# Optimization experiments

Measured on AMD Instinct MI355X. Metric: run time of the kernel, lower is better.

Reference implementation:

```python
"""Hybrid chunk-causal streaming-encoder block (DEPTH layers).

Inputs:  x   (BATCH, SEQ, D_MODEL) float32 residual stream
         mem (BATCH, N_MEM, D_MODEL) float32 fixed memory tokens
         plus all learned parameters (see setup_inputs).
Output:  (BATCH, SEQ, D_MODEL)

Per layer (pre-RMSNorm, plain residual adds):
  x += 1/2 * SwiGLU(norm(x))
  h = norm(x); one combined input projection h @ w_in, columns split into
      HGRN2 [q | f | i | g], RG-LRU [x-branch | gelu-gate], branch gates [gate_A | gate_B]
  y_A = HGRN2 gated linear recurrence (state expansion, chunkwise form) -> D_MODEL
  y_B = causal depthwise conv(4) -> RG-LRU (associative scan) * gelu gate -> D_MODEL
  x += (sigmoid(gate_A) * y_A + sigmoid(gate_B) * y_B) @ w_out
  x += CrossAttention(norm(x), norm(mem))   (4 heads, 256 memory tokens)
  x += 1/2 * SwiGLU(norm(x))
final RMSNorm.
"""
import jax, jax.numpy as jnp
from jax import lax

D_MODEL = 2048
BATCH = 8
SEQ = 4096
DEPTH = 1

CHUNK = 64
N_MEM = 256
HG_WIDTH = D_MODEL // 2
HG_KDIM = 128
HG_HEADS = HG_WIDTH // HG_KDIM
HG_VDIM = HG_WIDTH // HG_HEADS
LRU_WIDTH = D_MODEL // 2
LRU_BLOCKS = 8
LRU_BLOCK = LRU_WIDTH // LRU_BLOCKS
CONV_WIDTH = 4
LRU_C = 8.0
XA_HEADS = 4
XA_HEAD_DIM = D_MODEL // XA_HEADS
D_FF = 256 * ((8 * D_MODEL // 3 + 255) // 256)
N_BRANCH = 2
IN_COLS = 4 * HG_WIDTH + 2 * LRU_WIDTH + N_BRANCH * D_MODEL
EPS = 1e-6


def rms_norm(x, g):
    xf = x.astype(jnp.float32)
    y = xf * lax.rsqrt(jnp.mean(xf * xf, axis=-1, keepdims=True) + EPS)
    return (y * g.astype(jnp.float32)).astype(x.dtype)


def swiglu(h, w_up, w_down):
    gate, up = jnp.split(h @ w_up, 2, axis=-1)
    return (jax.nn.silu(gate) * up) @ w_down


def hgrn2_chunked(q, f_logit, v, lb):
    '''HGRN2 recurrence per head: S_t = diag(f_t) S_{t-1} + (1 - f_t) outer v_t, o_t = S_t^T q_t.
    q, f_logit: (B,S,H,K); v: (B,S,H,V); lb: (H,K) lower bound of the forget gate.
    Chunkwise form: inter-chunk via carried state, intra-chunk via masked decayed scores.'''
    B, S, H, K = q.shape
    V = v.shape[-1]
    nc = S // CHUNK
    qf = jax.nn.silu(q.astype(jnp.float32))
    f = lb + (1.0 - lb) * jax.nn.sigmoid(f_logit.astype(jnp.float32))
    log_f = jnp.log(f)
    k = 1.0 - f
    vf = v.astype(jnp.float32)

    def to_chunks(t):
        return t.reshape(B, nc, CHUNK, H, t.shape[-1]).transpose(1, 0, 3, 2, 4)

    tri = jnp.tril(jnp.ones((CHUNK, CHUNK), dtype=bool))

    def step(state, inp):
        qc, kc, vc, gc = inp
        b = jnp.cumsum(gc, axis=2)
        o_inter = jnp.einsum('bhtk,bhkv->bhtv', qc * jnp.exp(b), state)
        rel = b[:, :, :, None, :] - b[:, :, None, :, :]
        decay = jnp.where(tri[None, None, :, :, None], jnp.exp(jnp.minimum(rel, 0.0)), 0.0)
        scores = jnp.einsum('bhtk,bhsk,bhtsk->bhts', qc, kc, decay)
        o_intra = jnp.einsum('bhts,bhsv->bhtv', scores, vc)
        b_last = b[:, :, -1, :]
        k_dec = kc * jnp.exp(b_last[:, :, None, :] - b)
        state = jnp.exp(b_last)[..., None] * state + jnp.einsum('bhsk,bhsv->bhkv', k_dec, vc)
        return state, o_inter + o_intra

    state0 = jnp.zeros((B, H, K, V), jnp.float32)
    _, o = lax.scan(step, state0, (to_chunks(qf), to_chunks(k), to_chunks(vf), to_chunks(log_f)))
    return o.transpose(1, 0, 3, 2, 4).reshape(B, S, H, V)


def rglru_branch(xb, gate, conv_w, conv_b, wa, ba, wx, bx, lam):
    '''Griffin recurrent branch: causal depthwise conv -> RG-LRU, times gelu gate. xb, gate: (B,S,W).'''
    B, S, W = xb.shape
    xp = jnp.pad(xb, ((0, 0), (CONV_WIDTH - 1, 0), (0, 0)))
    xc = conv_b
    for j in range(CONV_WIDTH):
        xc = xc + xp[:, CONV_WIDTH - 1 - j:CONV_WIDTH - 1 - j + S, :] * conv_w[j]
    blocks = xc.reshape(B, S, LRU_BLOCKS, LRU_BLOCK)
    r = jax.nn.sigmoid((jnp.einsum('bsnh,nhk->bsnk', blocks, wa).reshape(B, S, W) + ba).astype(jnp.float32))
    i = jax.nn.sigmoid((jnp.einsum('bsnh,nhk->bsnk', blocks, wx).reshape(B, S, W) + bx).astype(jnp.float32))
    log_a = LRU_C * r * jax.nn.log_sigmoid(lam.astype(jnp.float32))
    a = jnp.exp(log_a)
    mult = jnp.sqrt(-jnp.expm1(2.0 * log_a))
    mult = jnp.where((jnp.arange(S) == 0)[None, :, None], 1.0, mult)
    u = xc.astype(jnp.float32) * i * mult

    def combine(c1, c2):
        a1, b1 = c1
        a2, b2 = c2
        return (a1 * a2, a2 * b1 + b2)

    _, h = lax.associative_scan(combine, (a, u), axis=1)
    return (h * jax.nn.gelu(gate.astype(jnp.float32))).astype(xb.dtype)


def cross_attention(h, m, wq, wkv, wo):
    B, S, D = h.shape
    M = m.shape[1]
    q = (h @ wq).reshape(B, S, XA_HEADS, XA_HEAD_DIM)
    k, v = jnp.split(m @ wkv, 2, axis=-1)
    k = k.reshape(B, M, XA_HEADS, XA_HEAD_DIM)
    v = v.reshape(B, M, XA_HEADS, XA_HEAD_DIM)
    s = jnp.einsum('bshd,bmhd->bhsm', q, k).astype(jnp.float32) * (XA_HEAD_DIM ** -0.5)
    p = jax.nn.softmax(s, axis=-1).astype(v.dtype)
    o = jnp.einsum('bhsm,bmhd->bshd', p, v).reshape(B, S, D)
    return o @ wo


def setup_inputs(seed: int = 0) -> dict:
    key = jax.random.key(seed)
    ks = jax.random.split(key, 32)
    f32 = jnp.float32

    def nrm(k, shape, fan_in):
        return jax.random.normal(k, shape, f32) * (fan_in ** -0.5)

    def gain(k, shape):
        return 1.0 + 0.05 * jax.random.normal(k, shape, f32)

    def bias(k, shape):
        return 0.01 * jax.random.normal(k, shape, f32)

    u = jax.random.uniform(ks[16], (DEPTH, LRU_WIDTH), f32, minval=0.9, maxval=0.999)
    p = u ** (1.0 / LRU_C)
    lam = jnp.log(p) - jnp.log1p(-p)
    return {
        'x': jax.random.normal(ks[0], (BATCH, SEQ, D_MODEL), f32),
        'mem': jax.random.normal(ks[1], (BATCH, N_MEM, D_MODEL), f32),
        'ffn1_norm': gain(ks[2], (DEPTH, D_MODEL)),
        'ffn1_w_up': nrm(ks[3], (DEPTH, D_MODEL, 2 * D_FF), D_MODEL),
        'ffn1_w_down': nrm(ks[4], (DEPTH, D_FF, D_MODEL), D_FF),
        'mix_norm': gain(ks[5], (DEPTH, D_MODEL)),
        'w_in': nrm(ks[6], (DEPTH, D_MODEL, IN_COLS), D_MODEL),
        'b_gate': bias(ks[7], (DEPTH, N_BRANCH, D_MODEL)),
        'hgrn_lb_logits': 0.5 * jax.random.normal(ks[8], (DEPTH + 1, HG_WIDTH), f32),
        'hgrn_norm': gain(ks[9], (DEPTH, HG_WIDTH)),
        'conv_w': 0.5 * jax.random.normal(ks[10], (DEPTH, CONV_WIDTH, LRU_WIDTH), f32),
        'conv_b': bias(ks[11], (DEPTH, LRU_WIDTH)),
        'lru_wa': nrm(ks[12], (DEPTH, LRU_BLOCKS, LRU_BLOCK, LRU_BLOCK), LRU_BLOCK),
        'lru_ba': bias(ks[13], (DEPTH, LRU_WIDTH)),
        'lru_wx': nrm(ks[14], (DEPTH, LRU_BLOCKS, LRU_BLOCK, LRU_BLOCK), LRU_BLOCK),
        'lru_bx': bias(ks[15], (DEPTH, LRU_WIDTH)),
        'lru_lambda': lam,
        'w_branch_a': nrm(ks[17], (DEPTH, HG_WIDTH, D_MODEL), HG_WIDTH),
        'w_branch_b': nrm(ks[18], (DEPTH, LRU_WIDTH, D_MODEL), LRU_WIDTH),
        'w_out': nrm(ks[19], (DEPTH, D_MODEL, D_MODEL), D_MODEL),
        'xattn_norm': gain(ks[20], (DEPTH, D_MODEL)),
        'mem_norm': gain(ks[21], (DEPTH, D_MODEL)),
        'xattn_wq': nrm(ks[22], (DEPTH, D_MODEL, D_MODEL), D_MODEL),
        'xattn_wkv': nrm(ks[23], (DEPTH, D_MODEL, 2 * D_MODEL), D_MODEL),
        'xattn_wo': nrm(ks[24], (DEPTH, D_MODEL, D_MODEL), D_MODEL),
        'ffn2_norm': gain(ks[25], (DEPTH, D_MODEL)),
        'ffn2_w_up': nrm(ks[26], (DEPTH, D_MODEL, 2 * D_FF), D_MODEL),
        'ffn2_w_down': nrm(ks[27], (DEPTH, D_FF, D_MODEL), D_FF),
        'final_norm': gain(ks[28], (D_MODEL,)),
    }


def reference(x, mem, ffn1_norm, ffn1_w_up, ffn1_w_down, mix_norm, w_in, b_gate,
              hgrn_lb_logits, hgrn_norm, conv_w, conv_b, lru_wa, lru_ba, lru_wx, lru_bx,
              lru_lambda, w_branch_a, w_branch_b, w_out, xattn_norm, mem_norm, xattn_wq,
              xattn_wkv, xattn_wo, ffn2_norm, ffn2_w_up, ffn2_w_down, final_norm):
    B, S, D = x.shape
    lb_table = jnp.cumsum(jax.nn.softmax(hgrn_lb_logits.astype(jnp.float32), axis=0), axis=0)
    splits = [HG_WIDTH, 2 * HG_WIDTH, 3 * HG_WIDTH, 4 * HG_WIDTH,
              4 * HG_WIDTH + LRU_WIDTH, 4 * HG_WIDTH + 2 * LRU_WIDTH]
    for l in range(DEPTH):
        x = x + 0.5 * swiglu(rms_norm(x, ffn1_norm[l]), ffn1_w_up[l], ffn1_w_down[l])

        h = rms_norm(x, mix_norm[l])
        proj = h @ w_in[l]
        q_a, f_a, i_a, g_a, x_b, gate_b, gates = jnp.split(proj, splits, axis=-1)

        lb = lb_table[l].reshape(HG_HEADS, HG_KDIM)
        o_a = hgrn2_chunked(q_a.reshape(B, S, HG_HEADS, HG_KDIM),
                            f_a.reshape(B, S, HG_HEADS, HG_KDIM),
                            i_a.reshape(B, S, HG_HEADS, HG_VDIM), lb)
        o_a = rms_norm(o_a, hgrn_norm[l].reshape(HG_HEADS, HG_VDIM))
        y_a = (o_a.reshape(B, S, HG_WIDTH) * jax.nn.silu(g_a.astype(jnp.float32))).astype(x.dtype)

        y_b = rglru_branch(x_b, gate_b, conv_w[l], conv_b[l], lru_wa[l], lru_ba[l],
                           lru_wx[l], lru_bx[l], lru_lambda[l])

        g = jax.nn.sigmoid(gates.reshape(B, S, N_BRANCH, D) + b_gate[l])
        merged = g[:, :, 0, :] * (y_a @ w_branch_a[l]) + g[:, :, 1, :] * (y_b @ w_branch_b[l])
        x = x + merged @ w_out[l]

        x = x + cross_attention(rms_norm(x, xattn_norm[l]), rms_norm(mem, mem_norm[l]),
                                xattn_wq[l], xattn_wkv[l], xattn_wo[l])

        x = x + 0.5 * swiglu(rms_norm(x, ffn2_norm[l]), ffn2_w_up[l], ffn2_w_down[l])
    return rms_norm(x, final_norm)
```

## Files before the change

kernel.hip:

```cpp
#ifndef DBG_YB_SCALE
#define DBG_YB_SCALE 1.f
#endif
#include <hip/hip_runtime.h>
#include <hip/hip_cooperative_groups.h>
#include <cstdio>
#include <cstdint>
namespace cg = cooperative_groups;

#define LAS __attribute__((address_space(3)))
typedef unsigned short bf16_t;
typedef short bf16x8 __attribute__((ext_vector_type(8)));
typedef float f32x4 __attribute__((ext_vector_type(4)));
typedef unsigned u32x4 __attribute__((ext_vector_type(4)));
typedef unsigned u32x2 __attribute__((ext_vector_type(2)));

constexpr int T = 32768, D = 2048, DFF = 5632, NBATCH = 8, SEQ = 4096, HW = 1024, NMEM = 256, XH = 4, XD = 512;
constexpr float EPS = 1e-6f;
constexpr int NTHREADS = 512;
constexpr int STAGE_BYTES = 131072, LDS_BYTES = STAGE_BYTES + 16384;

constexpr size_t MiB = 1ull << 20;
constexpr size_t WS_CTL = 0;
constexpr size_t WS_W = 1 * MiB;
constexpr size_t E_WUP1 = 0, E_WDN1 = E_WUP1 + 23068672ull, E_WIN = E_WDN1 + 11534336ull, E_WAB = E_WIN + 20971520ull, E_WOUT = E_WAB + 4194304ull,
// ... 3 lines not shown
constexpr size_t WS_XN = 222 * MiB;
constexpr size_t WS_YAB = 350 * MiB;
constexpr size_t WS_BIG = 478 * MiB;
constexpr size_t WS_HB = WS_BIG;
constexpr size_t WS_QS = WS_BIG, WS_KK = WS_BIG + 64 * MiB, WS_VV = WS_BIG + 128 * MiB, WS_GS = WS_BIG + 192 * MiB, WS_XB = WS_BIG + 256 * MiB,
                 WS_GB = WS_BIG + 320 * MiB, WS_LF = WS_BIG + 384 * MiB;
constexpr size_t WS_GAB = WS_BIG + 256 * MiB;
constexpr size_t WS_MG = WS_BIG;
constexpr size_t WS_Q = WS_BIG + 128 * MiB;
constexpr size_t WS_P = WS_BIG + 256 * MiB;
constexpr size_t WS_O = WS_BIG + 320 * MiB;
constexpr size_t WS_KMAT = WS_BIG + 512 * MiB;
constexpr size_t WS_VT = WS_BIG + 520 * MiB;
constexpr size_t WS_MEMN = WS_BIG + 528 * MiB;
constexpr size_t WS_END = WS_BIG + 536 * MiB;
static_assert(WS_END <= 1024 * MiB, "workspace");

typedef float f32x2_c __attribute__((ext_vector_type(2)));
typedef __bf16 bf16x2_c __attribute__((ext_vector_type(2)));
__device__ __forceinline__ unsigned cvt_pk_bf16(float lo, float hi) { f32x2_c v = {lo, hi}; bf16x2_c r = __builtin_convertvector(v, bf16x2_c); return __builtin_bit_cast(unsigned, r); }
__device__ __forceinline__ bf16_t f2bf(float f) { return (bf16_t)(cvt_pk_bf16(f, 0.f) & 0xffffu); }
__device__ __forceinline__ float bf2f(bf16_t b) { return __uint_as_float(((unsigned)b) << 16); }
__device__ __forceinline__ float bflo(unsigned w) { return __uint_as_float(w << 16); }
__device__ __forceinline__ float bfhi(unsigned w) { return __uint_as_float(w & 0xffff0000u); }
__device__ __forceinline__ float sigm(float x) { return __builtin_amdgcn_rcpf(1.f + __expf(-x)); }
__device__ __forceinline__ float siluf(float x) { return x * sigm(x); }
__device__ __forceinline__ float gelu_tanh(float x) { return x * sigm(1.5957691216f * (x + 0.044715f * x * x * x)); }
__device__ __forceinline__ float wave_sum(float v) {
#pragma unroll
    for (int o = 1; o < 64; o <<= 1) v += __shfl_xor(v, o);
    return v;
}
#define LDS_WAIT() asm volatile("s_waitcnt lgkmcnt(0)" ::: "memory")

namespace pg8 {
constexpr int BM = 256, BK = 64, HALF = 128, HTB = HALF * BK * 2, NXCD = 8, WGM = 8;
__host__ __device__ __forceinline__ int lds_byte(int r, int c) { const int st = (r >> 4) * 2 + (c >> 5), rr = r & 15, cc = c & 31, ob = rr * 64 + cc * 2; return st * 1024 + (ob ^ (((ob >> 9) & 1) << 5)); }
__host__ __device__ __forceinline__ void stage_rc(int b, int& R, int& C) { const int st = b / 1024, sb = b % 1024, swz = sb ^ (((sb >> 9) & 1) << 5); R = (st >> 1) * 16 + swz / 64; C = (st & 1) * 32 + (swz % 64) / 2; }
__host__ __device__ __forceinline__ int perm32(int rho) { const int n = rho >> 4, i = rho & 15; return 8 * (i >> 2) + 4 * n + (i & 3); }

struct Unit { int pm, pn; size_t aoff, boff, ooff; };

struct StdOrder {
    int nM, nN, nwg, G, c; size_t ta, tb, ldc; int ocols;
    __device__ void init(int M, int N, int G_, int c_, int lda, int ldb, int ldc_, int ocols_) { nM = M / BM; nN = N / BM; nwg = nM * nN; G = G_; c = c_; ta = (size_t)BM * lda * 2; tb = (size_t)BM * ldb * 2; ldc = (size_t)ldc_; ocols = ocols_; }
    __device__ bool next(int i, Unit& u) const {
        const long L = (long)i * G + c; if (L >= nwg) return false;
        int wgid = (int)L; { const int q = nwg / NXCD, r = nwg % NXCD, xcd = wgid % NXCD, off = wgid / NXCD; wgid = (xcd < r ? xcd * (q + 1) : r * (q + 1) + (xcd - r) * q) + off; }
        const int nig = WGM * nN, gid = wgid / nig, fm = gid * WGM, gsz = (nM - fm) < WGM ? (nM - fm) : WGM;
        u.pm = fm + ((wgid % nig) % gsz); u.pn = (wgid % nig) / gsz;
        u.aoff = (size_t)u.pm * ta; u.boff = (size_t)u.pn * tb; u.ooff = (size_t)u.pm * BM * ldc + (size_t)u.pn * ocols; return true;
    }
};
struct ScoreOrder {
    int G, c;
    __device__ bool next(int i, Unit& u) const {
        const int L = i * G + c; if (L >= NBATCH * XH * 16) return false;
        const int qt = L & 15, h = (L >> 4) & 3, b = L >> 6;
        u.pm = L; u.pn = 0;
        u.aoff = ((size_t)(b * SEQ + qt * 256) * D + (size_t)h * XD) * 2; u.boff = ((size_t)(b * NMEM) * D + (size_t)h * XD) * 2; u.ooff = (size_t)L * 65536; return true;
    }
};
struct PvOrder {
    int G, c;
    __device__ bool next(int i, Unit& u) const {
        const int L = i * G + c; if (L >= NBATCH * XH * 16 * 2) return false;
        const int nh = L & 1, U = L >> 1, qt = U & 15, h = (U >> 4) & 3, b = U >> 6;
        u.pm = U; u.pn = nh;
        u.aoff = (size_t)U * 65536 * 2; u.boff = ((size_t)(h * XD + nh * 256) * D + (size_t)b * NMEM) * 2;
        u.ooff = (size_t)(b * SEQ + qt * 256) * D + (size_t)(h * XD + nh * 256); return true;
    }
};

template <class Epi, class Sched, bool ALIGN_EPI = true, bool SP2 = true>
__device__ __forceinline__ void gemm_phase(LAS unsigned char* lds, const bf16_t* Ag, const bf16_t* Btg, const int K, const int lda, const int ldb, const Sched& S, const Epi& E) {
    const int tid = threadIdx.x, wid = __builtin_amdgcn_readfirstlane(tid >> 6), lane = tid & 63, wr = wid >> 2, wc = wid & 3, fr = lane & 15, fq = lane >> 4;
    const int nt = K / BK;
    unsigned voffA[2], voffB[2];
#pragma unroll
    for (int i = 0; i < 2; ++i) { int R, C; stage_rc(tid * 16 + i * 8192, R, C); const int Rb = Epi::PERM ? ((R & ~31) + perm32(R & 31)) : R;
        voffA[i] = (unsigned)(R * lda + C) * 2u; voffB[i] = (unsigned)(Rb * ldb + C) * 2u; }
    const size_t kstep = (size_t)(BK * 2);
    const size_t hstepA = (size_t)HALF * lda * 2, hstepB = (size_t)HALF * ldb * 2;
    const unsigned ldsw = (unsigned)wid * 1024u;
    const int aoff = lds_byte(wr * 64 + fr, fq * 8), boff = lds_byte(wc * 32 + fr, fq * 8);
#define PG8_SA(b, h) (((b) * 2 + (h)) * HTB)
#define PG8_SB(b, h) ((4 + (b) * 2 + (h)) * HTB)
#define PG8_STAGE(bufoff, gbase, voff) do { _Pragma("unroll") for (int _i = 0; _i < 2; ++_i) \
        __builtin_amdgcn_global_load_lds((const unsigned*)((const char*)(gbase) + (voff)[_i]), (LAS unsigned*)(lds + (bufoff) + ldsw + _i * 8192), 16, 0, 0); } while (0)
#define PG8_LDA(dst, b, h) do { _Pragma("unroll") for (int m = 0; m < 4; ++m) _Pragma("unroll") for (int k = 0; k < 2; ++k) dst[m][k] = *(const LAS bf16x8*)(lds + PG8_SA(b, h) + aoff + m * 2048 + k * 1024); } while (0)
#define PG8_LDB(dst, b, h) do { _Pragma("unroll") for (int n = 0; n < 2; ++n) _Pragma("unroll") for (int k = 0; k < 2; ++k) dst[n][k] = *(const LAS bf16x8*)(lds + PG8_SB(b, h) + boff + n * 2048 + k * 1024); } while (0)
#define PG8_MMA(ai, bj, At, Bt) do { __builtin_amdgcn_s_setprio(1); _Pragma("unroll") for (int m = 0; m < 4; ++m) _Pragma("unroll") for (int n = 0; n < 2; ++n) _Pragma("unroll") for (int k = 0; k < 2; ++k) \
        acc[ai][bj][m][n] = __builtin_amdgcn_mfma_f32_16x16x32_bf16(Bt[n][k], At[m][k], acc[ai][bj][m][n], 0, 0, 0); __builtin_amdgcn_s_setprio(0); } while (0)
#define PG8_WAIT_V(n) asm volatile("s_waitcnt vmcnt(" #n ")" ::: "memory")
#define PG8_WAIT_L(n) asm volatile("s_waitcnt lgkmcnt(" #n ")" ::: "memory")
#define PG8_BAR __builtin_amdgcn_s_barrier()
#define PG8_SCHED __builtin_amdgcn_sched_barrier(0)
    Unit cur, nxt; int ui = 0;
    if (!S.next(0, cur)) return;
    f32x4 acc[2][2][4][2];
#pragma unroll
    for (int a = 0; a < 2; ++a)
#pragma unroll
        for (int b = 0; b < 2; ++b)
#pragma unroll
            for (int m = 0; m < 4; ++m)
#pragma unroll
                for (int n = 0; n < 2; ++n) acc[a][b][m][n] = (f32x4){0.f, 0.f, 0.f, 0.f};
    bf16x8 At[4][2], B0[2][2], B1[2][2];
    const char* cA = (const char*)Ag + cur.aoff; const char* cB = (const char*)Btg + cur.boff;
    if constexpr (SP2) {
        PG8_STAGE(PG8_SB(0, 0), cB, voffB); PG8_STAGE(PG8_SB(0, 1), cB + hstepB, voffB); PG8_STAGE(PG8_SA(0, 0), cA, voffA); PG8_STAGE(PG8_SA(0, 1), cA + hstepA, voffA);
        if (wr == 1) PG8_BAR;
        PG8_WAIT_V(2); PG8_BAR;
        PG8_STAGE(PG8_SB(1, 0), cB + kstep, voffB); PG8_STAGE(PG8_SA(1, 0), cA + kstep, voffA); PG8_STAGE(PG8_SB(1, 1), cB + hstepB + kstep, voffB);
        PG8_WAIT_V(6); PG8_BAR;
    } else {
    PG8_STAGE(PG8_SB(0, 0), cB, voffB); PG8_STAGE(PG8_SA(0, 0), cA, voffA); PG8_STAGE(PG8_SB(0, 1), cB + hstepB, voffB); PG8_STAGE(PG8_SA(0, 1), cA + hstepA, voffA);
    if (wr == 1) PG8_BAR;
    PG8_WAIT_V(4); PG8_BAR;
    PG8_STAGE(PG8_SB(1, 0), cB + kstep, voffB); PG8_STAGE(PG8_SA(1, 0), cA + kstep, voffA); PG8_STAGE(PG8_SB(1, 1), cB + hstepB + kstep, voffB);
    PG8_WAIT_V(6); PG8_BAR;
    }
// ... 187 lines not shown
#pragma unroll
                for (int bj = 0; bj < 2; ++bj) {
                    const size_t r = row0 + ai * 128 + m * 16; const int col = col0 + bj * 128;
                    const u32x4 b = *(const u32x4*)(GAB + r * 4096 + PASS * 2048 + col);
                    f32x4 v0 = acc[ai][bj][m][0], v1 = acc[ai][bj][m][1];
                    v0[0] *= bflo(b.x); v0[1] *= bfhi(b.x); v0[2] *= bflo(b.y); v0[3] *= bfhi(b.y);
                    v1[0] *= bflo(b.z); v1[1] *= bfhi(b.z); v1[2] *= bflo(b.w); v1[3] *= bfhi(b.w);
                    if (PASS == 1) {
                        const u32x4 p = *(const u32x4*)(MG + r * D + col);
                        v0[0] += bflo(p.x); v0[1] += bfhi(p.x); v0[2] += bflo(p.y); v0[3] += bfhi(p.y);
                        v1[0] += bflo(p.z); v1[1] += bfhi(p.z); v1[2] += bflo(p.w); v1[3] += bfhi(p.w);
                    }
                    *(u32x4*)(MG + r * D + col) = pack8(v0, v1);
                }
    }
};
struct EpiSoftmax {
    static constexpr bool PERM = true, MIDK = false;
    bf16_t* P; LAS float* SM; LAS float* SS;
    __device__ __forceinline__ void operator()(Acc& acc, const Unit& u, int wr, int wc, int fr, int fq) const {
        float mx[2][4];
#pragma unroll
        for (int ai = 0; ai < 2; ++ai)
#pragma unroll
            for (int m = 0; m < 4; ++m) {
                float v = -3.0e38f;
#pragma unroll
                for (int bj = 0; bj < 2; ++bj)
#pragma unroll
                    for (int n = 0; n < 2; ++n)
#pragma unroll
                        for (int j = 0; j < 4; ++j) v = fmaxf(v, acc[ai][bj][m][n][j]);
                v = fmaxf(v, __shfl_xor(v, 16)); v = fmaxf(v, __shfl_xor(v, 32));
                if (fq == 0) SM[(ai * 128 + wr * 64 + m * 16 + fr) * 4 + wc] = v;
            }
        LDS_WAIT(); __builtin_amdgcn_s_barrier(); asm volatile("" ::: "memory");
#pragma unroll
        for (int ai = 0; ai < 2; ++ai)
#pragma unroll
            for (int m = 0; m < 4; ++m) {
                const f32x4 q = *(const LAS f32x4*)(SM + (ai * 128 + wr * 64 + m * 16 + fr) * 4);
                const float M = fmaxf(fmaxf(q[0], q[1]), fmaxf(q[2], q[3]));
                float s = 0.f;
#pragma unroll
                for (int bj = 0; bj < 2; ++bj)
#pragma unroll
                    for (int n = 0; n < 2; ++n)
#pragma unroll
                        for (int j = 0; j < 4; ++j) { const float e = __expf(acc[ai][bj][m][n][j] - M); acc[ai][bj][m][n][j] = e; s += e; }
                s += __shfl_xor(s, 16); s += __shfl_xor(s, 32);
                if (fq == 0) SS[(ai * 128 + wr * 64 + m * 16 + fr) * 4 + wc] = s;
            }
        LDS_WAIT(); __builtin_amdgcn_s_barrier(); asm volatile("" ::: "memory");
        bf16_t* base = P + u.ooff + (size_t)(wr * 64 + fr) * 256 + wc * 32 + 8 * fq;
#pragma unroll
        for (int ai = 0; ai < 2; ++ai)
#pragma unroll
            for (int m = 0; m < 4; ++m) {
                const f32x4 q = *(const LAS f32x4*)(SS + (ai * 128 + wr * 64 + m * 16 + fr) * 4);
                const float inv = __builtin_amdgcn_rcpf((q[0] + q[1]) + (q[2] + q[3]));
#pragma unroll
                for (int bj = 0; bj < 2; ++bj)
                    *(u32x4*)(base + (size_t)(ai * 128 + m * 16) * 256 + bj * 128) = pack8(acc[ai][bj][m][0] * inv, acc[ai][bj][m][1] * inv);
            }
    }
};
}

struct Args {
    const float* in[29]; float* out; unsigned char* ws; int ph_lo, ph_hi;
};

__device__ __forceinline__ void tr_load(const float* W, int N, int k0, int n0, int lane, f32x4 (&r)[8]) {
#pragma unroll
    for (int i = 0; i < 8; ++i) r[i] = __builtin_nontemporal_load((const f32x4*)(W + (size_t)(k0 + 8 * i + (lane >> 3)) * N + n0 + 4 * (lane & 7)));
}
__device__ __forceinline__ void tr_store(const f32x4 (&r)[8], bf16_t* WT, int dstK, size_t drow0, int kdst0, int k0, LAS float* scr, int lane) {
#pragma unroll
    for (int i = 0; i < 8; ++i) { LAS float* d = scr + (8 * i + (lane >> 3)) * 33 + 4 * (lane & 7); d[0] = r[i][0]; d[1] = r[i][1]; d[2] = r[i][2]; d[3] = r[i][3]; }
    LDS_WAIT();
    const int c = lane & 7;
#pragma unroll
    for (int j = 0; j < 4; ++j) { const int n = (lane >> 3) + 8 * j; const LAS float* s = scr + (8 * c) * 33 + n;
        u32x4 o; o.x = cvt_pk_bf16(s[0 * 33], s[1 * 33]); o.y = cvt_pk_bf16(s[2 * 33], s[3 * 33]); o.z = cvt_pk_bf16(s[4 * 33], s[5 * 33]); o.w = cvt_pk_bf16(s[6 * 33], s[7 * 33]);
        *(u32x4*)(WT + (drow0 + n) * dstK + kdst0 + k0 + 8 * c) = o; }
    LDS_WAIT();
}
__device__ __forceinline__ size_t tr_drow(int n0, int mode) {
    if (mode == 1) { const int half = n0 >= DFF ? 1 : 0, nn = n0 - half * DFF; return (size_t)(nn >> 7) * 256 + half * 128 + (nn & 127); }
    return (size_t)n0;
}
__device__ __forceinline__ void transpose_matrix(const float* W, int K, int N, bf16_t* WT, int dstK, int kdst0, int mode, LAS float* scr, int gw, int NGW, int lane) {
    const int nblk = N / 32, items = (K / 64) * nblk;
    for (int it = gw; it < items; it += 2 * NGW) {
        const int it2 = it + NGW; const bool two = it2 < items;
        const int kb = it / nblk, nb = it % nblk, kb2 = two ? it2 / nblk : kb, nb2 = two ? it2 % nblk : nb;
        f32x4 ra[8], rb[8];
        tr_load(W, N, kb * 64, nb * 32, lane, ra);
        tr_load(W, N, kb2 * 64, nb2 * 32, lane, rb);
        tr_store(ra, WT, dstK, tr_drow(nb * 32, mode), kdst0, kb * 64, scr, lane);
        if (two) tr_store(rb, WT, dstK, tr_drow(nb2 * 32, mode), kdst0, kb2 * 64, scr, lane);
    }
}
__device__ __forceinline__ void rms_row_bf16(const float* xrow, const float* g, bf16_t* orow, int lane) {
    f32x4 v[8]; float s = 0.f;
#pragma unroll
    for (int j = 0; j < 8; ++j) { v[j] = __builtin_nontemporal_load((const f32x4*)xrow + lane + 64 * j); s += (v[j][0] * v[j][0] + v[j][1] * v[j][1]) + (v[j][2] * v[j][2] + v[j][3] * v[j][3]); }
    const float rstd = rsqrtf(wave_sum(s) * (1.f / D) + EPS);
#pragma unroll
    for (int j = 0; j < 8; ++j) { const f32x4 gg = ((const f32x4*)g)[lane + 64 * j]; u32x2 o; o.x = cvt_pk_bf16(v[j][0] * rstd * gg[0], v[j][1] * rstd * gg[1]); o.y = cvt_pk_bf16(v[j][2] * rstd * gg[2], v[j][3] * rstd * gg[3]);
        __builtin_nontemporal_store(o, (u32x2*)orow + lane + 64 * j); }
}
__device__ __forceinline__ void rms_row2_bf16(const float* xa, const float* xb, const float* g, bf16_t* oa, bf16_t* ob, int lane) {
    f32x4 va[8], vb[8]; float sa = 0.f, sb = 0.f;
#pragma unroll
    for (int j = 0; j < 8; ++j) { va[j] = __builtin_nontemporal_load((const f32x4*)xa + lane + 64 * j); vb[j] = __builtin_nontemporal_load((const f32x4*)xb + lane + 64 * j); }
#pragma unroll
    for (int j = 0; j < 8; ++j) { sa += (va[j][0] * va[j][0] + va[j][1] * va[j][1]) + (va[j][2] * va[j][2] + va[j][3] * va[j][3]); sb += (vb[j][0] * vb[j][0] + vb[j][1] * vb[j][1]) + (vb[j][2] * vb[j][2] + vb[j][3] * vb[j][3]); }
    const float ra = rsqrtf(wave_sum(sa) * (1.f / D) + EPS), rb = rsqrtf(wave_sum(sb) * (1.f / D) + EPS);
#pragma unroll
    for (int j = 0; j < 8; ++j) { const f32x4 gg = ((const f32x4*)g)[lane + 64 * j]; u32x2 o;
        o.x = cvt_pk_bf16(va[j][0] * ra * gg[0], va[j][1] * ra * gg[1]); o.y = cvt_pk_bf16(va[j][2] * ra * gg[2], va[j][3] * ra * gg[3]); __builtin_nontemporal_store(o, (u32x2*)oa + lane + 64 * j);
        o.x = cvt_pk_bf16(vb[j][0] * rb * gg[0], vb[j][1] * rb * gg[1]); o.y = cvt_pk_bf16(vb[j][2] * rb * gg[2], vb[j][3] * rb * gg[3]); __builtin_nontemporal_store(o, (u32x2*)ob + lane + 64 * j); }
}
__device__ __forceinline__ void norm_all_bf16(const float* src, const float* g, bf16_t* dst, int gw, int NGW, int lane) {
    int m = gw;
    for (; m + NGW < T; m += 2 * NGW) rms_row2_bf16(src + (size_t)m * D, src + (size_t)(m + NGW) * D, g, dst + (size_t)m * D, dst + (size_t)(m + NGW) * D, lane);
    for (; m < T; m += NGW) rms_row_bf16(src + (size_t)m * D, g, dst + (size_t)m * D, lane);
}
__device__ __forceinline__ void rms_row_f32(float* xrow, const float* g, int lane) {
    f32x4 v[8]; float s = 0.f;
#pragma unroll
    for (int j = 0; j < 8; ++j) { v[j] = __builtin_nontemporal_load((const f32x4*)xrow + lane + 64 * j); s += (v[j][0] * v[j][0] + v[j][1] * v[j][1]) + (v[j][2] * v[j][2] + v[j][3] * v[j][3]); }
    const float rstd = rsqrtf(wave_sum(s) * (1.f / D) + EPS);
#pragma unroll
    for (int j = 0; j < 8; ++j) { const f32x4 gg = ((const f32x4*)g)[lane + 64 * j]; __builtin_nontemporal_store(v[j] * rstd * gg, (f32x4*)xrow + lane + 64 * j); }
}

#define MFMA16(a, b, c) __builtin_amdgcn_mfma_f32_16x16x32_bf16((a), (b), (c), 0, 0, 0)
__device__ __forceinline__ void hgrn_item(LAS unsigned char* lds, int item, const bf16_t* QS, const float* LF, const bf16_t* KK, const bf16_t* VV, bf16_t* YAB) {
    const int tid = threadIdx.x, lane = tid & 63, wid = tid >> 6, l15 = lane & 15, quad = lane >> 4;
    const int b = item >> 4, h = (item >> 1) & 7, vh = item & 1;
    LAS bf16_t* QT = (LAS bf16_t*)(lds + 0);
    LAS bf16_t* KT = (LAS bf16_t*)(lds + 17408);
    LAS bf16_t* QH = (LAS bf16_t*)(lds + 34816);
    LAS bf16_t* KD = (LAS bf16_t*)(lds + 52224);
    LAS bf16_t* VT = (LAS bf16_t*)(lds + 70656);
    LAS bf16_t* PP = (LAS bf16_t*)(lds + 79872);
    LAS bf16_t* ST = (LAS bf16_t*)(lds + 89088);
    LAS float* DD = (LAS float*)(lds + 106496);
    LAS float* PS = (LAS float*)(lds + 107008);
    const int k = tid & 127, part = tid >> 7;
    const int vv = tid & 63, sg = tid >> 6;
    const size_t row0 = (size_t)b * SEQ;
// ... 233 lines not shown
    if (threadIdx.x == 0) {
        unsigned* bar = b.bar;
        __builtin_amdgcn_s_waitcnt(0);
        unsigned nloc = b.st[0], nx = b.st[1];
        if (nloc == 0u) { xcd_barrier_complete(bar, b.x, nloc, nx); b.st[0] = nloc; b.st[1] = nx; }
        const unsigned old = xb_add(&bar[XB_XSUB(b.x)], 1u);
        const unsigned gen = old / nloc;
        if (old + 1u == (gen + 1u) * nloc) {
            __builtin_amdgcn_fence(__ATOMIC_RELEASE, "agent");
            asm volatile("s_waitcnt vmcnt(0)" ::: "memory");
            const unsigned og = xb_add(&bar[XB_TOP], 1u);
            const unsigned tg = og / nx;
            if (og + 1u == (tg + 1u) * nx) xb_add(&bar[XB_TOPGEN], 1u);
            else XB_SPIN(xb_ld(&bar[XB_TOPGEN]) == tg, bar);
            __builtin_amdgcn_fence(__ATOMIC_ACQUIRE, "agent");
            xb_add(&bar[XB_XGEN(b.x)], 1u);
            asm volatile("s_waitcnt vmcnt(0)" ::: "memory");
        } else {
            XB_SPIN(xb_ld(&bar[XB_XGEN(b.x)]) == gen, bar);
            __builtin_amdgcn_fence(__ATOMIC_ACQUIRE, "agent");
            asm volatile("s_waitcnt vmcnt(0)" ::: "memory");
        }
    }
    __syncthreads();
}

__global__ void __launch_bounds__(NTHREADS, 2) fwd_kernel(Args args) {
    extern __shared__ __attribute__((aligned(16))) unsigned char lds_raw[];
    LAS unsigned char* lds = (LAS unsigned char*)lds_raw;
    cg::grid_group grid = cg::this_grid();
    const int tid = threadIdx.x, lane = tid & 63, wave = __builtin_amdgcn_readfirstlane(tid >> 6);
    const int G = gridDim.x, bid = blockIdx.x;
    const int gw = bid * 8 + wave, NGW = G * 8;
    unsigned char* ws = args.ws;
    const float* x = args.in[0]; const float* mem = args.in[1];
    const float* ffn1_norm = args.in[2]; const float* ffn1_w_up = args.in[3]; const float* ffn1_w_down = args.in[4];
    const float* mix_norm = args.in[5]; const float* w_in = args.in[6]; const float* b_gate = args.in[7];
    const float* lb_logits = args.in[8]; const float* hgrn_norm = args.in[9];
    const float* conv_w = args.in[10]; const float* conv_b = args.in[11];
    const float* lru_wa = args.in[12]; const float* lru_ba = args.in[13]; const float* lru_wx = args.in[14]; const float* lru_bx = args.in[15]; const float* lru_lambda = args.in[16];
    const float* w_branch_a = args.in[17]; const float* w_branch_b = args.in[18]; const float* w_out = args.in[19];
    const float* xattn_norm = args.in[20]; const float* mem_norm = args.in[21]; const float* xattn_wq = args.in[22]; const float* xattn_wkv = args.in[23]; const float* xattn_wo = args.in[24];
    const float* ffn2_norm = args.in[25]; const float* ffn2_w_up = args.in[26]; const float* ffn2_w_down = args.in[27]; const float* final_norm = args.in[28];
    float* out = args.out;
    bf16_t* Wb = (bf16_t*)(ws + WS_W);
    bf16_t *WUP1 = Wb + E_WUP1, *WDN1 = Wb + E_WDN1, *WIN = Wb + E_WIN, *WAB = Wb + E_WAB, *WOUT = Wb + E_WOUT, *WQ = Wb + E_WQ, *WKV = Wb + E_WKV, *WO = Wb + E_WO,
           *WUP2 = Wb + E_WUP2, *WDN2 = Wb + E_WDN2, *WLA = Wb + E_WLA, *WLX = Wb + E_WLX;
    float* LB = (float*)(ws + WS_CTL);
    bf16_t* XN = (bf16_t*)(ws + WS_XN); bf16_t* YAB = (bf16_t*)(ws + WS_YAB); bf16_t* HB = (bf16_t*)(ws + WS_HB);
    bf16_t *QS = (bf16_t*)(ws + WS_QS), *KK = (bf16_t*)(ws + WS_KK), *VV = (bf16_t*)(ws + WS_VV), *GS = (bf16_t*)(ws + WS_GS), *XB = (bf16_t*)(ws + WS_XB), *GB = (bf16_t*)(ws + WS_GB);
    float* LF = (float*)(ws + WS_LF);
    bf16_t *GAB = (bf16_t*)(ws + WS_GAB), *MG = (bf16_t*)(ws + WS_MG), *Qb = (bf16_t*)(ws + WS_Q), *Pb = (bf16_t*)(ws + WS_P), *Ob = (bf16_t*)(ws + WS_O);
    bf16_t *KMAT = (bf16_t*)(ws + WS_KMAT), *VT = (bf16_t*)(ws + WS_VT), *MEMN = (bf16_t*)(ws + WS_MEMN);

    const int lo = args.ph_lo, hi = args.ph_hi;
#ifndef DUP_MASK
#define DUP_MASK 0
#endif
#ifndef PH_MASK
#define PH_MASK 0x3ffff
#endif
#define IN(k) (((PH_MASK >> (k)) & 1) && lo <= (k) && (k) < hi)
#define SEAM(k) do { if (lo <= (k) && (k) + 1 < hi) { if ((k) == 0) { asm volatile("s_waitcnt vmcnt(0) lgkmcnt(0)" ::: "memory"); __syncthreads(); grid.sync(); \
        if (tid == 0) { __builtin_amdgcn_fence(__ATOMIC_ACQUIRE, "agent"); asm volatile("s_waitcnt vmcnt(0)" ::: "memory"); } __syncthreads(); } else { xcd_barrier(xbar); } } } while (0)
    volatile LAS unsigned* MISC = (volatile LAS unsigned*)(lds + STAGE_BYTES + 12288);
    if (tid < 4) MISC[tid] = 0u;
    __syncthreads();
    XcdBarrier xbar = xcd_barrier_post((unsigned*)(ws + WS_CTL + 131072), MISC);

    if (IN(0)) {
        LAS float* scr = (LAS float*)(lds + wave * 16384);
        transpose_matrix(ffn1_w_up, D, 2 * DFF, WUP1, D, 0, 1, scr, gw, NGW, lane);
        transpose_matrix(ffn1_w_down, DFF, D, WDN1, DFF, 0, 0, scr, gw, NGW, lane);
        transpose_matrix(w_in, D, 10240, WIN, D, 0, 0, scr, gw, NGW, lane);
        transpose_matrix(w_branch_a, HW, D, WAB, D, 0, 0, scr, gw, NGW, lane);
        transpose_matrix(w_branch_b, HW, D, WAB, D, HW, 0, scr, gw, NGW, lane);
        transpose_matrix(w_out, D, D, WOUT, D, 0, 0, scr, gw, NGW, lane);
        transpose_matrix(xattn_wq, D, D, WQ, D, 0, 0, scr, gw, NGW, lane);
        transpose_matrix(xattn_wkv, D, 2 * D, WKV, D, 0, 0, scr, gw, NGW, lane);
        transpose_matrix(xattn_wo, D, D, WO, D, 0, 0, scr, gw, NGW, lane);
        transpose_matrix(ffn2_w_up, D, 2 * DFF, WUP2, D, 0, 1, scr, gw, NGW, lane);
        transpose_matrix(ffn2_w_down, DFF, D, WDN2, DFF, 0, 0, scr, gw, NGW, lane);
        for (int nb = 0; nb < 8; ++nb) {
            transpose_matrix(lru_wa + nb * 16384, 128, 128, WLA + nb * 16384, 128, 0, 0, scr, gw, NGW, lane);
            transpose_matrix(lru_wx + nb * 16384, 128, 128, WLX + nb * 16384, 128, 0, 0, scr, gw, NGW, lane);
        }
        norm_all_bf16(x, ffn1_norm, XN, gw, NGW, lane);
        for (int m = gw; m < NBATCH * NMEM; m += NGW) rms_row_bf16(mem + (size_t)m * D, mem_norm, MEMN + (size_t)m * D, lane);
        for (int i = bid * NTHREADS + tid; i < HW; i += G * NTHREADS) LB[i] = sigm(lb_logits[i] - lb_logits[HW + i]);
        __syncthreads();
    }
    SEAM(0);
    if (IN(1)) { pg8::StdOrder S; S.init(T, 2 * DFF, G, bid, D, D, DFF, 128); pg8::EpiSwiGLU E{HB}; pg8::gemm_phase(lds, XN, WUP1, D, D, D, S, E); }
    SEAM(1);
    if (IN(2)) { pg8::StdOrder S; S.init(T, D, G, bid, DFF, DFF, D, 256); pg8::EpiResid E{x, out, 0.5f}; pg8::gemm_phase(lds, HB, WDN1, DFF, DFF, DFF, S, E); }
    SEAM(2);
    if (IN(3)) {
        { pg8::StdOrder S; S.init(NBATCH * NMEM, D, G, bid, D, D, D, 256); pg8::EpiBf16 E{KMAT, D, 1.f}; pg8::gemm_phase(lds, MEMN, WKV, D, D, D, S, E); }
        { pg8::StdOrder S; S.init(D, NBATCH * NMEM, G, (bid + 64) % G, D, D, D, 256); pg8::EpiBf16 E{VT, D, 1.f}; pg8::gemm_phase(lds, WKV + (size_t)D * D, MEMN, D, D, D, S, E); }
        norm_all_bf16(out, mix_norm, XN, gw, NGW, lane);
    }
    SEAM(3);
    if (IN(4)) { pg8::StdOrder S; S.init(T, 6144, G, bid, D, D, HW, 256); pg8::EpiWin E{QS, KK, VV, GS, XB, GB, LF, LB}; pg8::gemm_phase(lds, XN, WIN, D, D, D, S, E); }
    SEAM(4);
    for (int rep_ = 0; rep_ < (((DUP_MASK >> 5) & 1) ? 2 : 1); ++rep_)
    if (IN(5)) {
        for (int it = bid; it < 256; it += G) {
            if (it < 128) hgrn_item(lds, it, QS, LF, KK, VV, YAB);
            else lru_item(lds, it - 128, XB, GB, conv_w, conv_b, WLA, WLX, lru_ba, lru_bx, lru_lambda, YAB);
        }
    }
    SEAM(5);
    if (IN(6)) {
        for (int m = gw; m < T; m += NGW) {
            bf16_t* orow = YAB + (size_t)m * D + lane * 16;
            const u32x4 a = *(const u32x4*)orow, b2 = *(const u32x4*)(orow + 8);
            float v[16] = {bflo(a.x), bfhi(a.x), bflo(a.y), bfhi(a.y), bflo(a.z), bfhi(a.z), bflo(a.w), bfhi(a.w), bflo(b2.x), bfhi(b2.x), bflo(b2.y), bfhi(b2.y), bflo(b2.z), bfhi(b2.z), bflo(b2.w), bfhi(b2.w)};
            float s = 0.f;
#pragma unroll
            for (int i = 0; i < 16; ++i) s += v[i] * v[i];
            s += __shfl_xor(s, 1); s += __shfl_xor(s, 2); s += __shfl_xor(s, 4);
            const float rstd = rsqrtf(s * (1.f / 128.f) + EPS);
            const bf16_t* grow = GS + (size_t)m * HW + lane * 16;
            const u32x4 ga = *(const u32x4*)grow, gb2 = *(const u32x4*)(grow + 8);
            const float gsv[16] = {bflo(ga.x), bfhi(ga.x), bflo(ga.y), bfhi(ga.y), bflo(ga.z), bfhi(ga.z), bflo(ga.w), bfhi(ga.w), bflo(gb2.x), bfhi(gb2.x), bflo(gb2.y), bfhi(gb2.y), bflo(gb2.z), bfhi(gb2.z), bflo(gb2.w), bfhi(gb2.w)};
            const float* hn = hgrn_norm + lane * 16;
#pragma unroll
            for (int i = 0; i < 16; ++i) v[i] = v[i] * rstd * hn[i] * gsv[i];
            u32x4 o0, o1;
            o0.x = cvt_pk_bf16(v[0], v[1]); o0.y = cvt_pk_bf16(v[2], v[3]); o0.z = cvt_pk_bf16(v[4], v[5]); o0.w = cvt_pk_bf16(v[6], v[7]);
            o1.x = cvt_pk_bf16(v[8], v[9]); o1.y = cvt_pk_bf16(v[10], v[11]); o1.z = cvt_pk_bf16(v[12], v[13]); o1.w = cvt_pk_bf16(v[14], v[15]);
            *(u32x4*)orow = o0; *(u32x4*)(orow + 8) = o1;
        }
        __syncthreads();
        { pg8::StdOrder S; S.init(T, 4096, G, bid, D, D, 4096, 256); pg8::EpiGates E{GAB, b_gate}; pg8::gemm_phase(lds, XN, WIN + (size_t)6144 * D, D, D, D, S, E); }
    }
    SEAM(6);
    if (IN(7)) {
        pg8::StdOrder S; S.init(T, D, G, bid, D, D, D, 256);
        { pg8::EpiMerge<0> E{GAB, MG}; pg8::gemm_phase(lds, YAB, WAB, HW, D, D, S, E); }
        { pg8::EpiMerge<1> E{GAB, MG}; pg8::gemm_phase(lds, YAB + HW, WAB + HW, HW, D, D, S, E); }
    }
    SEAM(7);
    if (IN(8)) { pg8::StdOrder S; S.init(T, D, G, bid, D, D, D, 256); pg8::EpiResid E{out, out, 1.f}; pg8::gemm_phase(lds, MG, WOUT, D, D, D, S, E); }
    SEAM(8);
    if (IN(9)) { norm_all_bf16(out, xattn_norm, XN, gw, NGW, lane); }
    SEAM(9);
    if (IN(10)) { pg8::StdOrder S; S.init(T, D, G, bid, D, D, D, 256); pg8::EpiBf16 E{Qb, D, 0.044194173824159216f}; pg8::gemm_phase(lds, XN, WQ, D, D, D, S, E); }
    SEAM(10);
    if (IN(11)) { pg8::ScoreOrder S{G, bid}; pg8::EpiSoftmax E{Pb, (LAS float*)(lds + STAGE_BYTES), (LAS float*)(lds + STAGE_BYTES + 4096)}; pg8::gemm_phase<pg8::EpiSoftmax, pg8::ScoreOrder, false, false>(lds, Qb, KMAT, XD, D, D, S, E); }
    SEAM(11);
    if (IN(12)) { pg8::PvOrder S{G, bid}; pg8::EpiBf16 E{Ob, D, 1.f}; pg8::gemm_phase<pg8::EpiBf16, pg8::PvOrder, false, false>(lds, Pb, VT, NMEM, NMEM, D, S, E); }
    SEAM(12);
    if (IN(13)) { pg8::StdOrder S; S.init(T, D, G, bid, D, D, D, 256); pg8::EpiResid E{out, out, 1.f}; pg8::gemm_phase(lds, Ob, WO, D, D, D, S, E); }
    SEAM(13);
    if (IN(14)) { norm_all_bf16(out, ffn2_norm, XN, gw, NGW, lane); }
    SEAM(14);
    if (IN(15)) { pg8::StdOrder S; S.init(T, 2 * DFF, G, bid, D, D, DFF, 128); pg8::EpiSwiGLU E{HB}; pg8::gemm_phase(lds, XN, WUP2, D, D, D, S, E); }
    SEAM(15);
    if (IN(16)) { pg8::StdOrder S; S.init(T, D, G, bid, DFF, DFF, D, 256); pg8::EpiResid E{out, out, 0.5f}; pg8::gemm_phase(lds, HB, WDN2, DFF, DFF, DFF, S, E); }
    SEAM(16);
    if (IN(17)) { for (int m = gw; m < T; m += NGW) rms_row_f32(out + (size_t)m * D, final_norm, lane); }
#undef IN
#undef SEAM
}

constexpr int N_PHASES = 18;

extern "C" void kernel_launch(void* const* d_in, const int* in_sizes, int n_in, void* d_out, int out_size, void* d_ws, size_t ws_size, hipStream_t stream) {
    static int grid = 0;
    if (grid == 0) {
        if (n_in != 29 || out_size != T * D || ws_size < WS_END) { fprintf(stderr, "kernel_launch: unexpected shapes (n_in %d, out %d, ws %zu)\n", n_in, out_size, ws_size); grid = -1; return; }
        int dev = 0, cus = 0, per_cu = 0;
        (void)hipGetDevice(&dev);
        (void)hipDeviceGetAttribute(&cus, hipDeviceAttributeMultiprocessorCount, dev);
        if (hipFuncSetAttribute((const void*)fwd_kernel, hipFuncAttributeMaxDynamicSharedMemorySize, LDS_BYTES) != hipSuccess) { fprintf(stderr, "kernel_launch: hipFuncSetAttribute failed\n"); grid = -1; return; }
        if (hipOccupancyMaxActiveBlocksPerMultiprocessor(&per_cu, (const void*)fwd_kernel, NTHREADS, LDS_BYTES) != hipSuccess || per_cu < 1) { fprintf(stderr, "kernel_launch: occupancy query gave %d\n", per_cu); per_cu = 1; }
        (void)hipGetLastError();
        grid = cus * 1;
        if (grid <= 0) grid = 256;
    }
    if (grid < 0) return;
    (void)hipMemsetAsync((char*)d_ws + WS_CTL + 131072, 0, 16384, stream);
    Args a{};
    for (int i = 0; i < 29; ++i) a.in[i] = (const float*)d_in[i];
    a.out = (float*)d_out; a.ws = (unsigned char*)d_ws; a.ph_lo = 0; a.ph_hi = N_PHASES;
    void* kargs[] = {&a};
    hipError_t e = hipLaunchCooperativeKernel((const void*)fwd_kernel, dim3(grid), dim3(NTHREADS), kargs, LDS_BYTES, stream);
    if (e != hipSuccess) fprintf(stderr, "kernel_launch: cooperative launch failed: %s (grid %d)\n", hipGetErrorString(e), grid);
}
```

Measured before the change: 7.296 ms.

## Reassociate cross-attention: fold Wq into memory keys and Wo into values

Cross-attention is reassociated so the query projection is folded into the memory keys (K·Wq^T per batch and head) and the output projection is folded into the values (Wo·V per batch and head). Scores then come straight from the normed activations against precomputed 256-row key matrices, and P times (V·Wo) is applied as a single GEMM with K=1024 that accumulates into the residual. This removes the full T×D×D query projection and the separate PV GEMM, in exchange for small per-batch precompute GEMMs and a larger score GEMM with K=2048. The weight transpose helper is also simplified to scalar loads, and Wq is now converted without transposition.

```diff
diff --git a/kernel.hip b/kernel.hip
--- a/kernel.hip
+++ b/kernel.hip
@@ -79,23 +79,37 @@
         u.aoff = (size_t)u.pm * ta; u.boff = (size_t)u.pn * tb; u.ooff = (size_t)u.pm * BM * ldc + (size_t)u.pn * ocols; return true;
     }
 };
+struct MtOrder {
+    int G, c;
+    __device__ bool next(int i, Unit& u) const {
+        const int L = i * G + c; if (L >= 256) return false;
+        const int nt = L & 7, bh = L >> 3, b = bh >> 2, h = bh & 3;
+        u.pm = bh; u.pn = nt;
+        u.aoff = ((size_t)(b * NMEM) * D + (size_t)h * XD) * 2; u.boff = ((size_t)(nt * 256) * D + (size_t)h * XD) * 2; u.ooff = (size_t)bh * 256 * D + (size_t)nt * 256; return true;
+    }
+};
+struct NtOrder {
+    int G, c;
+    __device__ bool next(int i, Unit& u) const {
+        const int L = i * G + c; if (L >= 256) return false;
+        const int mt = L & 7, bh = L >> 3, b = bh >> 2, h = bh & 3;
+        u.pm = mt; u.pn = bh;
+        u.aoff = ((size_t)(mt * 256) * D + (size_t)h * XD) * 2; u.boff = ((size_t)(b * NMEM) * D + (size_t)h * XD) * 2; u.ooff = (size_t)b * D * 1024 + (size_t)(mt * 256) * 1024 + (size_t)h * 256; return true;
+    }
+};
 struct ScoreOrder {
     int G, c;
     __device__ bool next(int i, Unit& u) const {
         const int L = i * G + c; if (L >= NBATCH * XH * 16) return false;
         const int qt = L & 15, h = (L >> 4) & 3, b = L >> 6;
         u.pm = L; u.pn = 0;
-        u.aoff = ((size_t)(b * SEQ + qt * 256) * D + (size_t)h * XD) * 2; u.boff = ((size_t)(b * NMEM) * D + (size_t)h * XD) * 2; u.ooff = (size_t)L * 65536; return true;
-    }
-};
-struct PvOrder {
-    int G, c;
+        u.aoff = (size_t)(b * SEQ + qt * 256) * D * 2; u.boff = (size_t)(b * XH + h) * 256 * D * 2; u.ooff = (size_t)(b * SEQ + qt * 256) * 1024 + (size_t)h * 256; return true;
+    }
+};
+struct OutOrder : StdOrder {
     __device__ bool next(int i, Unit& u) const {
-        const int L = i * G + c; if (L >= NBATCH * XH * 16 * 2) return false;
-        const int nh = L & 1, U = L >> 1, qt = U & 15, h = (U >> 4) & 3, b = U >> 6;
-        u.pm = U; u.pn = nh;
-        u.aoff = (size_t)U * 65536 * 2; u.boff = ((size_t)(h * XD + nh * 256) * D + (size_t)b * NMEM) * 2;
-        u.ooff = (size_t)(b * SEQ + qt * 256) * D + (size_t)(h * XD + nh * 256); return true;
+        if (!StdOrder::next(i, u)) return false;
+        u.boff += (size_t)(u.pm >> 4) * D * 1024 * 2; return true;
     }
 };
 
@@ -389,7 +403,7 @@
                 if (fq == 0) SS[(ai * 128 + wr * 64 + m * 16 + fr) * 4 + wc] = s;
             }
         LDS_WAIT(); __builtin_amdgcn_s_barrier(); asm volatile("" ::: "memory");
-        bf16_t* base = P + u.ooff + (size_t)(wr * 64 + fr) * 256 + wc * 32 + 8 * fq;
+        bf16_t* base = P + u.ooff + (size_t)(wr * 64 + fr) * 1024 + wc * 32 + 8 * fq;
 #pragma unroll
         for (int ai = 0; ai < 2; ++ai)
 #pragma unroll
@@ -398,7 +412,7 @@
                 const float inv = __builtin_amdgcn_rcpf((q[0] + q[1]) + (q[2] + q[3]));
 #pragma unroll
                 for (int bj = 0; bj < 2; ++bj)
-                    *(u32x4*)(base + (size_t)(ai * 128 + m * 16) * 256 + bj * 128) = pack8(acc[ai][bj][m][0] * inv, acc[ai][bj][m][1] * inv);
+                    *(u32x4*)(base + (size_t)(ai * 128 + m * 16) * 1024 + bj * 128) = pack8(acc[ai][bj][m][0] * inv, acc[ai][bj][m][1] * inv);
             }
     }
 };
@@ -408,13 +422,9 @@
     const float* in[29]; float* out; unsigned char* ws; int ph_lo, ph_hi;
 };
 
-__device__ __forceinline__ void tr_load(const float* W, int N, int k0, int n0, int lane, f32x4 (&r)[8]) {
-#pragma unroll
-    for (int i = 0; i < 8; ++i) r[i] = __builtin_nontemporal_load((const f32x4*)(W + (size_t)(k0 + 8 * i + (lane >> 3)) * N + n0 + 4 * (lane & 7)));
-}
-__device__ __forceinline__ void tr_store(const f32x4 (&r)[8], bf16_t* WT, int dstK, size_t drow0, int kdst0, int k0, LAS float* scr, int lane) {
-#pragma unroll
-    for (int i = 0; i < 8; ++i) { LAS float* d = scr + (8 * i + (lane >> 3)) * 33 + 4 * (lane & 7); d[0] = r[i][0]; d[1] = r[i][1]; d[2] = r[i][2]; d[3] = r[i][3]; }
+__device__ __forceinline__ void transpose_item(const float* W, int N, bf16_t* WT, int dstK, size_t drow0, int kdst0, int k0, int n0, LAS float* scr, int lane) {
+#pragma unroll 8
+    for (int i = 0; i < 32; ++i) { const int kk = 2 * i + (lane >> 5); scr[kk * 33 + (lane & 31)] = W[(size_t)(k0 + kk) * N + n0 + (lane & 31)]; }
     LDS_WAIT();
     const int c = lane & 7;
 #pragma unroll
@@ -423,20 +433,13 @@
         *(u32x4*)(WT + (drow0 + n) * dstK + kdst0 + k0 + 8 * c) = o; }
     LDS_WAIT();
 }
-__device__ __forceinline__ size_t tr_drow(int n0, int mode) {
-    if (mode == 1) { const int half = n0 >= DFF ? 1 : 0, nn = n0 - half * DFF; return (size_t)(nn >> 7) * 256 + half * 128 + (nn & 127); }
-    return (size_t)n0;
-}
 __device__ __forceinline__ void transpose_matrix(const float* W, int K, int N, bf16_t* WT, int dstK, int kdst0, int mode, LAS float* scr, int gw, int NGW, int lane) {
     const int nblk = N / 32, items = (K / 64) * nblk;
-    for (int it = gw; it < items; it += 2 * NGW) {
-        const int it2 = it + NGW; const bool two = it2 < items;
-        const int kb = it / nblk, nb = it % nblk, kb2 = two ? it2 / nblk : kb, nb2 = two ? it2 % nblk : nb;
-        f32x4 ra[8], rb[8];
-        tr_load(W, N, kb * 64, nb * 32, lane, ra);
-        tr_load(W, N, kb2 * 64, nb2 * 32, lane, rb);
-        tr_store(ra, WT, dstK, tr_drow(nb * 32, mode), kdst0, kb * 64, scr, lane);
-        if (two) tr_store(rb, WT, dstK, tr_drow(nb2 * 32, mode), kdst0, kb2 * 64, scr, lane);
+    for (int it = gw; it < items; it += NGW) {
+        const int kb = it / nblk, nb = it % nblk, n0 = nb * 32;
+        size_t drow0 = (size_t)n0;
+        if (mode == 1) { const int half = n0 >= DFF ? 1 : 0, nn = n0 - half * DFF; drow0 = (size_t)(nn >> 7) * 256 + half * 128 + (nn & 127); }
+        transpose_item(W, N, WT, dstK, drow0, kdst0, kb * 64, n0, scr, lane);
     }
 }
 __device__ __forceinline__ void rms_row_bf16(const float* xrow, const float* g, bf16_t* orow, int lane) {
@@ -776,6 +779,7 @@
     float* LF = (float*)(ws + WS_LF);
     bf16_t *GAB = (bf16_t*)(ws + WS_GAB), *MG = (bf16_t*)(ws + WS_MG), *Qb = (bf16_t*)(ws + WS_Q), *Pb = (bf16_t*)(ws + WS_P), *Ob = (bf16_t*)(ws + WS_O);
     bf16_t *KMAT = (bf16_t*)(ws + WS_KMAT), *VT = (bf16_t*)(ws + WS_VT), *MEMN = (bf16_t*)(ws + WS_MEMN);
+    bf16_t *MTb = YAB, *NTb = YAB + (size_t)32 * 256 * D;
 
     const int lo = args.ph_lo, hi = args.ph_hi;
 #ifndef DUP_MASK
@@ -800,7 +804,8 @@
         transpose_matrix(w_branch_a, HW, D, WAB, D, 0, 0, scr, gw, NGW, lane);
         transpose_matrix(w_branch_b, HW, D, WAB, D, HW, 0, scr, gw, NGW, lane);
         transpose_matrix(w_out, D, D, WOUT, D, 0, 0, scr, gw, NGW, lane);
-        transpose_matrix(xattn_wq, D, D, WQ, D, 0, 0, scr, gw, NGW, lane);
+        for (size_t i = ((size_t)gw * 64 + lane) * 8; i < (size_t)D * D; i += (size_t)NGW * 64 * 8)
+            *(u32x4*)(WQ + i) = pg8::pack8(*(const f32x4*)(xattn_wq + i), *(const f32x4*)(xattn_wq + i + 4));
         transpose_matrix(xattn_wkv, D, 2 * D, WKV, D, 0, 0, scr, gw, NGW, lane);
         transpose_matrix(xattn_wo, D, D, WO, D, 0, 0, scr, gw, NGW, lane);
         transpose_matrix(ffn2_w_up, D, 2 * DFF, WUP2, D, 0, 1, scr, gw, NGW, lane);
@@ -821,7 +826,7 @@
     SEAM(2);
     if (IN(3)) {
         { pg8::StdOrder S; S.init(NBATCH * NMEM, D, G, bid, D, D, D, 256); pg8::EpiBf16 E{KMAT, D, 1.f}; pg8::gemm_phase(lds, MEMN, WKV, D, D, D, S, E); }
-        { pg8::StdOrder S; S.init(D, NBATCH * NMEM, G, (bid + 64) % G, D, D, D, 256); pg8::EpiBf16 E{VT, D, 1.f}; pg8::gemm_phase(lds, WKV + (size_t)D * D, MEMN, D, D, D, S, E); }
+        { pg8::StdOrder S; S.init(NBATCH * NMEM, D, G, (bid + 64) % G, D, D, D, 256); pg8::EpiBf16 E{VT, D, 1.f}; pg8::gemm_phase(lds, MEMN, WKV + (size_t)D * D, D, D, D, S, E); }
         norm_all_bf16(out, mix_norm, XN, gw, NGW, lane);
     }
     SEAM(3);
@@ -868,15 +873,15 @@
     SEAM(7);
     if (IN(8)) { pg8::StdOrder S; S.init(T, D, G, bid, D, D, D, 256); pg8::EpiResid E{out, out, 1.f}; pg8::gemm_phase(lds, MG, WOUT, D, D, D, S, E); }
     SEAM(8);
-    if (IN(9)) { norm_all_bf16(out, xattn_norm, XN, gw, NGW, lane); }
+    if (IN(9)) {
+        { pg8::MtOrder S{G, bid}; pg8::EpiBf16 E{MTb, D, 0.044194173824159216f}; pg8::gemm_phase<pg8::EpiBf16, pg8::MtOrder, false, false>(lds, KMAT, WQ, XD, D, D, S, E); }
+        { pg8::NtOrder S{G, bid}; pg8::EpiBf16 E{NTb, 1024, 1.f}; pg8::gemm_phase<pg8::EpiBf16, pg8::NtOrder, false, false>(lds, WO, VT, XD, D, D, S, E); }
+        norm_all_bf16(out, xattn_norm, XN, gw, NGW, lane);
+    }
     SEAM(9);
-    if (IN(10)) { pg8::StdOrder S; S.init(T, D, G, bid, D, D, D, 256); pg8::EpiBf16 E{Qb, D, 0.044194173824159216f}; pg8::gemm_phase(lds, XN, WQ, D, D, D, S, E); }
-    SEAM(10);
-    if (IN(11)) { pg8::ScoreOrder S{G, bid}; pg8::EpiSoftmax E{Pb, (LAS float*)(lds + STAGE_BYTES), (LAS float*)(lds + STAGE_BYTES + 4096)}; pg8::gemm_phase<pg8::EpiSoftmax, pg8::ScoreOrder, false, false>(lds, Qb, KMAT, XD, D, D, S, E); }
+    if (IN(11)) { pg8::ScoreOrder S{G, bid}; pg8::EpiSoftmax E{Pb, (LAS float*)(lds + STAGE_BYTES), (LAS float*)(lds + STAGE_BYTES + 4096)}; pg8::gemm_phase<pg8::EpiSoftmax, pg8::ScoreOrder, false, false>(lds, XN, MTb, D, D, D, S, E); }
     SEAM(11);
-    if (IN(12)) { pg8::PvOrder S{G, bid}; pg8::EpiBf16 E{Ob, D, 1.f}; pg8::gemm_phase<pg8::EpiBf16, pg8::PvOrder, false, false>(lds, Pb, VT, NMEM, NMEM, D, S, E); }
-    SEAM(12);
-    if (IN(13)) { pg8::StdOrder S; S.init(T, D, G, bid, D, D, D, 256); pg8::EpiResid E{out, out, 1.f}; pg8::gemm_phase(lds, Ob, WO, D, D, D, S, E); }
+    if (IN(13)) { pg8::OutOrder S; S.init(T, D, G, bid, 1024, 1024, D, 256); pg8::EpiResid E{out, out, 1.f}; pg8::gemm_phase(lds, Pb, NTb, 1024, 1024, 1024, S, E); }
     SEAM(13);
     if (IN(14)) { norm_all_bf16(out, ffn2_norm, XN, gw, NGW, lane); }
     SEAM(14);
```

After: 7.010 ms. 3.9% less time.
